# Optimization experiments

Measured on AMD Instinct MI355X. Metric: run time of the kernel, lower is better.

## Reference

```python
"""Hybrid bidirectional encoder trunk (Hymba-style parallel head groups).

Each layer: h = RMSNorm(x); one combined input projection whose columns are
partitioned between a multi-head latent attention group (DeepSeek-V3 style,
low-rank q / kv compression, decoupled rotary key, bidirectional) and a
bidirectional Mamba-2 SSD group (grouped B/C, centred depthwise conv on x/B/C,
forward + backward chunked scans with separate decay parameters, gated RMSNorm
with SiLU gate). Group outputs are concatenated and passed through one output
projection, added to the residual. Then RMSNorm -> gated MLP with a centred
depthwise conv (width 3) on the gate branch before SiLU -> residual add.
A final RMSNorm closes the trunk.

Inputs:  x_prompt (BATCH, SEQ, D_MODEL), x_sample (DEC_BATCH, DEC_SEQ, D_MODEL),
         per-layer weights stacked on a leading DEPTH axis.
Outputs: (y_prompt (BATCH, SEQ, D_MODEL), y_sample (DEC_BATCH, DEC_SEQ, D_MODEL)).
"""
import jax, jax.numpy as jnp
from jax import lax
import numpy as np

D_MODEL = 1024
BATCH = 32
SEQ = 2048
DEPTH = 1
DEC_BATCH = 1
DEC_SEQ = 16384

MLA_HEADS = 16
QK_NOPE = 64
QK_ROPE = 32
V_HEAD = 64
Q_LORA = 384
KV_LORA = 256
MLA_WIDTH = MLA_HEADS * V_HEAD
ROPE_THETA = 10000.0
Q_BLOCK = 128
SSM_HEADS = 16
SSM_HEAD_DIM = 64
D_SSM = SSM_HEADS * SSM_HEAD_DIM
SSM_GROUPS = 2
D_STATE = 64
SSM_CONV = 3
CHUNK = 128
D_XBC = D_SSM + 2 * SSM_GROUPS * D_STATE
MIX_WIDTH = MLA_WIDTH + D_SSM
D_IN = Q_LORA + (KV_LORA + QK_ROPE) + D_SSM + D_XBC + 2 * SSM_HEADS
SPLITS = (Q_LORA,
          Q_LORA + KV_LORA + QK_ROPE,
          Q_LORA + KV_LORA + QK_ROPE + D_SSM,
          Q_LORA + KV_LORA + QK_ROPE + D_SSM + D_XBC)
D_FF = 2816
FFN_CONV = 3
EPS = 1e-6


def rmsnorm(x, w):
    xf = x.astype(jnp.float32)
    y = xf * lax.rsqrt(jnp.mean(xf * xf, axis=-1, keepdims=True) + EPS)
    return (y * w.astype(jnp.float32)).astype(x.dtype)


def dwconv_centred(x, w, b):
    K = w.shape[0]
    p = K // 2
    L = x.shape[1]
    xp = jnp.pad(x, ((0, 0), (p, p), (0, 0)))
    y = xp[:, 0:L] * w[0]
    for k in range(1, K):
        y = y + xp[:, k:k + L] * w[k]
    return y + b


def rope_tables(L):
    inv = ROPE_THETA ** (-jnp.arange(0, QK_ROPE, 2, dtype=jnp.float32) / QK_ROPE)
    ang = jnp.arange(L, dtype=jnp.float32)[:, None] * inv[None, :]
    return jnp.cos(ang), jnp.sin(ang)


def apply_rope(x, cos, sin):
    x1, x2 = jnp.split(x, 2, axis=-1)
    return jnp.concatenate([x1 * cos - x2 * sin, x2 * cos + x1 * sin], axis=-1).astype(x.dtype)


def mla(q_lat, kv_lat, q_a_norm, kv_a_norm, w_q_b, w_kv_b):
    b, L, _ = q_lat.shape
    q = (rmsnorm(q_lat, q_a_norm) @ w_q_b).reshape(b, L, MLA_HEADS, QK_NOPE + QK_ROPE)
    c_kv, k_rope = kv_lat[..., :KV_LORA], kv_lat[..., KV_LORA:]
    kv = (rmsnorm(c_kv, kv_a_norm) @ w_kv_b).reshape(b, L, MLA_HEADS, QK_NOPE + V_HEAD)
    k_nope, v = kv[..., :QK_NOPE], kv[..., QK_NOPE:]
    cos, sin = rope_tables(L)
    q_nope = q[..., :QK_NOPE]
    q_rope = apply_rope(q[..., QK_NOPE:], cos[:, None, :], sin[:, None, :])
    k_rope = apply_rope(k_rope, cos, sin)
    scale = (QK_NOPE + QK_ROPE) ** -0.5
    nb = L // Q_BLOCK

    def blocks(t):
        return jnp.moveaxis(t.reshape(b, nb, Q_BLOCK, *t.shape[2:]), 1, 0)

    def attend(qs):
        qn, qr = qs
        s = (jnp.einsum('bqhd,bkhd->bhqk', qn, k_nope, preferred_element_type=jnp.float32)
             + jnp.einsum('bqhr,bkr->bhqk', qr, k_rope, preferred_element_type=jnp.float32))
        p = jax.nn.softmax(s * scale, axis=-1)
        return jnp.einsum('bhqk,bkhv->bqhv', p.astype(v.dtype), v)

    o = lax.map(attend, (blocks(q_nope), blocks(q_rope)))
    return jnp.moveaxis(o, 0, 1).reshape(b, L, MLA_WIDTH)


def ssd_chunked(x, dt, A, Bm, Cm):
    b, L, H, P = x.shape
    G, N = Bm.shape[2], Bm.shape[3]
    hg = H // G
    c = L // CHUNK
    f32 = jnp.float32
    xf = x.astype(f32).reshape(b, c, CHUNK, G, hg, P)
    dtc = dt.reshape(b, c, CHUNK, G, hg)
    Bc = Bm.astype(f32).reshape(b, c, CHUNK, G, N)
    Cc = Cm.astype(f32).reshape(b, c, CHUNK, G, N)
    xdt = xf * dtc[..., None]
    acs = jnp.cumsum(dtc * A.reshape(G, hg), axis=2)
    acs_t = jnp.moveaxis(acs, 2, -1)
    seg = acs_t[..., :, None] - acs_t[..., None, :]
    lower = jnp.tril(jnp.ones((CHUNK, CHUNK), dtype=bool))
    Lm = jnp.exp(jnp.where(lower, seg, -jnp.inf))
    CB = jnp.einsum('bctgn,bcsgn->bcgts', Cc, Bc)
    y_diag = jnp.einsum('bcgts,bcghts,bcsghp->bctghp', CB, Lm, xdt)
    decay_to_end = jnp.exp(acs[:, :, -1:] - acs)
    states = jnp.einsum('bcsgn,bcsgh,bcsghp->bcghpn', Bc, decay_to_end, xdt)
    chunk_decay = jnp.exp(acs[:, :, -1])

    def step(h, inp):
        s_k, d_k = inp
        return h * d_k[..., None, None] + s_k, h

    h0 = jnp.zeros((b, G, hg, P, N), f32)
    _, h_prev = lax.scan(step, h0, (jnp.moveaxis(states, 1, 0), jnp.moveaxis(chunk_decay, 1, 0)))
    h_prev = jnp.moveaxis(h_prev, 0, 1)
    y_off = jnp.einsum('bctgn,bcghpn,bctgh->bctghp', Cc, h_prev, jnp.exp(acs))
    return (y_diag + y_off).reshape(b, L, H, P)


def ssd_mixer(z, xbc, dt_raw, conv_w, conv_b, dt_bias_f, dt_bias_b, a_log_f, a_log_b, d_skip, ssm_norm):
    b, L, _ = z.shape
    f32 = jnp.float32
    GN = SSM_GROUPS * D_STATE
    xbc = jax.nn.silu(dwconv_centred(xbc, conv_w, conv_b))
    xs = xbc[..., :D_SSM].reshape(b, L, SSM_HEADS, SSM_HEAD_DIM)
    Bm = xbc[..., D_SSM:D_SSM + GN].reshape(b, L, SSM_GROUPS, D_STATE)
    Cm = xbc[..., D_SSM + GN:].reshape(b, L, SSM_GROUPS, D_STATE)
    dt_f = jax.nn.softplus(dt_raw[..., :SSM_HEADS].astype(f32) + dt_bias_f.astype(f32))
    dt_b = jax.nn.softplus(dt_raw[..., SSM_HEADS:].astype(f32) + dt_bias_b.astype(f32))
    A_f = -jnp.exp(a_log_f.astype(f32))
    A_b = -jnp.exp(a_log_b.astype(f32))
    flip = lambda t: jnp.flip(t, axis=1)
    y_f = ssd_chunked(xs, dt_f, A_f, Bm, Cm)
    y_b = flip(ssd_chunked(flip(xs), flip(dt_b), A_b, flip(Bm), flip(Cm)))
    y = y_f + y_b + xs.astype(f32) * d_skip.astype(f32)[:, None]
    y = y.reshape(b, L, D_SSM).astype(z.dtype) * jax.nn.silu(z)
    gs = D_SSM // SSM_GROUPS
    y = rmsnorm(y.reshape(b, L, SSM_GROUPS, gs), ssm_norm.reshape(SSM_GROUPS, gs))
    return y.reshape(b, L, D_SSM)


def conv_ffn(h, w_gate, w_up, conv_w, conv_b, w_down):
    g = dwconv_centred(h @ w_gate, conv_w, conv_b)
    return (jax.nn.silu(g) * (h @ w_up)) @ w_down


def encoder(x, norm1, w_in, q_a_norm, kv_a_norm, w_q_b, w_kv_b, conv_w, conv_b,
            dt_bias_f, dt_bias_b, a_log_f, a_log_b, d_skip, ssm_norm, w_out,
            norm2, w_gate, w_up, ffn_conv_w, ffn_conv_b, w_down, final_norm):
    for l in range(DEPTH):
        h = rmsnorm(x, norm1[l])
        proj = h @ w_in[l]
        q_lat, kv_lat, z, xbc, dt_raw = jnp.split(proj, SPLITS, axis=-1)
        attn = mla(q_lat, kv_lat, q_a_norm[l], kv_a_norm[l], w_q_b[l], w_kv_b[l])
        ssm = ssd_mixer(z, xbc, dt_raw, conv_w[l], conv_b[l], dt_bias_f[l], dt_bias_b[l],
                        a_log_f[l], a_log_b[l], d_skip[l], ssm_norm[l])
        x = x + jnp.concatenate([attn, ssm], axis=-1) @ w_out[l]
        x = x + conv_ffn(rmsnorm(x, norm2[l]), w_gate[l], w_up[l], ffn_conv_w[l], ffn_conv_b[l], w_down[l])
    return rmsnorm(x, final_norm)


def setup_inputs(seed: int = 0) -> dict:
    key = jax.random.key(seed)
    ks = jax.random.split(key, 24)
    f32 = jnp.float32
    nrm = lambda k, shape, fan_in: jax.random.normal(k, shape, f32) * (fan_in ** -0.5)
    gain = lambda k, shape: 1.0 + 0.01 * jax.random.normal(k, shape, f32)
    dt0 = jnp.exp(jax.random.uniform(ks[10], (DEPTH, SSM_HEADS), f32, np.log(1e-3), np.log(1e-1)))
    dt1 = jnp.exp(jax.random.uniform(ks[11], (DEPTH, SSM_HEADS), f32, np.log(1e-3), np.log(1e-1)))
    inv_softplus = lambda d: d + jnp.log(-jnp.expm1(-d))
    return {
        "x_prompt": jax.random.normal(ks[0], (BATCH, SEQ, D_MODEL), f32),
        "x_sample": jax.random.normal(ks[1], (DEC_BATCH, DEC_SEQ, D_MODEL), f32),
        "norm1": gain(ks[2], (DEPTH, D_MODEL)),
        "w_in": nrm(ks[3], (DEPTH, D_MODEL, D_IN), D_MODEL),
        "q_a_norm": gain(ks[4], (DEPTH, Q_LORA)),
        "kv_a_norm": gain(ks[5], (DEPTH, KV_LORA)),
        "w_q_b": nrm(ks[6], (DEPTH, Q_LORA, MLA_HEADS * (QK_NOPE + QK_ROPE)), Q_LORA),
        "w_kv_b": nrm(ks[7], (DEPTH, KV_LORA, MLA_HEADS * (QK_NOPE + V_HEAD)), KV_LORA),
        "conv_w": nrm(ks[8], (DEPTH, SSM_CONV, D_XBC), SSM_CONV),
        "conv_b": 0.01 * jax.random.normal(ks[9], (DEPTH, D_XBC), f32),
        "dt_bias_f": inv_softplus(dt0),
        "dt_bias_b": inv_softplus(dt1),
        "a_log_f": jnp.log(jax.random.uniform(ks[12], (DEPTH, SSM_HEADS), f32, 1.0, 16.0)),
        "a_log_b": jnp.log(jax.random.uniform(ks[13], (DEPTH, SSM_HEADS), f32, 1.0, 16.0)),
        "d_skip": gain(ks[14], (DEPTH, SSM_HEADS)),
        "ssm_norm": gain(ks[15], (DEPTH, D_SSM)),
        "w_out": nrm(ks[16], (DEPTH, MIX_WIDTH, D_MODEL), MIX_WIDTH),
        "norm2": gain(ks[17], (DEPTH, D_MODEL)),
        "w_gate": nrm(ks[18], (DEPTH, D_MODEL, D_FF), D_MODEL),
        "w_up": nrm(ks[19], (DEPTH, D_MODEL, D_FF), D_MODEL),
        "ffn_conv_w": nrm(ks[20], (DEPTH, FFN_CONV, D_FF), FFN_CONV),
        "ffn_conv_b": 0.01 * jax.random.normal(ks[21], (DEPTH, D_FF), f32),
        "w_down": nrm(ks[22], (DEPTH, D_FF, D_MODEL), D_FF),
        "final_norm": gain(ks[23], (D_MODEL,)),
    }


def reference(x_prompt, x_sample, norm1, w_in, q_a_norm, kv_a_norm, w_q_b, w_kv_b, conv_w, conv_b,
              dt_bias_f, dt_bias_b, a_log_f, a_log_b, d_skip, ssm_norm, w_out,
              norm2, w_gate, w_up, ffn_conv_w, ffn_conv_b, w_down, final_norm):
    y_prompt = encoder(x_prompt, norm1, w_in, q_a_norm, kv_a_norm, w_q_b, w_kv_b, conv_w, conv_b,
                       dt_bias_f, dt_bias_b, a_log_f, a_log_b, d_skip, ssm_norm, w_out,
                       norm2, w_gate, w_up, ffn_conv_w, ffn_conv_b, w_down, final_norm)
    y_sample = encoder(x_sample, norm1, w_in, q_a_norm, kv_a_norm, w_q_b, w_kv_b, conv_w, conv_b,
                       dt_bias_f, dt_bias_b, a_log_f, a_log_b, d_skip, ssm_norm, w_out,
                       norm2, w_gate, w_up, ffn_conv_w, ffn_conv_b, w_down, final_norm)
    return (y_prompt, y_sample)
```

## Files before the change

kernel.hip:

```cpp
#include <hip/hip_runtime.h>
#include <hip/hip_cooperative_groups.h>
#include <cstdio>
#include <cstdint>
namespace cg = cooperative_groups;
namespace pg8 {
#define PG8_LAS __attribute__((address_space(3)))
typedef unsigned short bf16_t;
typedef short bf16x8 __attribute__((ext_vector_type(8)));
typedef float f32x4 __attribute__((ext_vector_type(4)));
typedef unsigned u32x4 __attribute__((ext_vector_type(4)));
constexpr int BM = 256, BK = 64, HALF = 128, HTB = HALF * BK * 2  , STAGE_BYTES = 8 * HTB, NXCD = 8, WGM = 8;
__host__ __device__ __forceinline__ int lds_byte(int r, int c) { const int st = (r >> 4) * 2 + (c >> 5), rr = r & 15, cc = c & 31, ob = rr * 64 + cc * 2; return st * 1024 + (ob ^ (((ob >> 9) & 1) << 5)); }
__host__ __device__ __forceinline__ void stage_rc(int b, int& R, int& C) { const int st = b / 1024, sb = b % 1024, swz = sb ^ (((sb >> 9) & 1) << 5); R = (st >> 1) * 16 + swz / 64; C = (st & 1) * 32 + (swz % 64) / 2; }
__host__ __device__ __forceinline__ int perm32(int rho) { const int n = rho >> 4, i = rho & 15; return 8 * (i >> 2) + 4 * n + (i & 3); }
struct Unit { int pm, pn; };
struct Gemm { const bf16_t* A; const bf16_t* Bt; int M, N, K, lda; };
struct StaticOrder {
    int nM, nN, nwg, G, c;
    __host__ __device__ void init(int M, int N, int G_, int c_) { nM = M / BM; nN = N / BM; nwg = nM * nN; G = G_; c = c_; }
    __host__ __device__ bool next(int i, Unit& u) const {
        const long L = (long)i * G + c; if (L >= nwg) return false;
        int wgid = (int)L; { const int q = nwg / NXCD, r = nwg % NXCD, xcd = wgid % NXCD, off = wgid / NXCD; wgid = (xcd < r ? xcd * (q + 1) : r * (q + 1) + (xcd - r) * q) + off; }
        const int nig = WGM * nN, gid = wgid / nig, fm = gid * WGM, gsz = (nM - fm) < WGM ? (nM - fm) : WGM;
        u.pm = fm + ((wgid % nig) % gsz); u.pn = (wgid % nig) / gsz; return true;
// ... 6 lines not shown
    int tid_ = threadIdx.x; asm volatile("" : "+v"(tid_)); const int tid = tid_, wid = __builtin_amdgcn_readfirstlane(tid >> 6), lane = tid & 63, wr = wid >> 2, wc = wid & 3, fr = lane & 15, fq = lane >> 4;
    const int K = g.K, nt = K / BK;
    unsigned voffA[2], voffB[2];
#pragma unroll
    for (int i = 0; i < 2; ++i) { int R, C; stage_rc(tid * 16 + i * 8192, R, C); const int Rb = Epi::PERM ? ((R & ~31) + perm32(R & 31)) : R;
        voffA[i] = (unsigned)(R * g.lda + C) * 2u; voffB[i] = (unsigned)(Rb * K + C) * 2u; }
    const size_t kstep = (size_t)(BK * 2);
    const size_t hstepB = (size_t)HALF * K * 2, hstepA = (size_t)HALF * g.lda * 2;
    const size_t tstepA = 2 * hstepA, tstepB = 2 * hstepB;
    const unsigned ldsw = (unsigned)wid * 1024u;
    const int aoff = lds_byte(wr * 64 + fr, fq * 8), boff = lds_byte(wc * 32 + fr, fq * 8);
#define PG8_SA(b, h) (((b) * 2 + (h)) * HTB)
#define PG8_SB(b, h) ((4 + (b) * 2 + (h)) * HTB)
#define PG8_STAGE(bufoff, gbase, voff) do { _Pragma("unroll") for (int _i = 0; _i < 2; ++_i) \
        __builtin_amdgcn_global_load_lds((const unsigned*)((const char*)(gbase) + (voff)[_i]), (PG8_LAS unsigned*)(lds + (bufoff) + ldsw + _i * 8192), 16, 0, 0); } while (0)
#define PG8_LDA(dst, b, h) do { _Pragma("unroll") for (int m = 0; m < 4; ++m) _Pragma("unroll") for (int k = 0; k < 2; ++k) dst[m][k] = *(const PG8_LAS bf16x8*)(lds + PG8_SA(b, h) + aoff + m * 2048 + k * 1024); } while (0)
#define PG8_LDB(dst, b, h) do { _Pragma("unroll") for (int n = 0; n < 2; ++n) _Pragma("unroll") for (int k = 0; k < 2; ++k) dst[n][k] = *(const PG8_LAS bf16x8*)(lds + PG8_SB(b, h) + boff + n * 2048 + k * 1024); } while (0)
#define PG8_MMA(ai, bj, At, Bt) do { __builtin_amdgcn_s_setprio(1); _Pragma("unroll") for (int m = 0; m < 4; ++m) _Pragma("unroll") for (int n = 0; n < 2; ++n) _Pragma("unroll") for (int k = 0; k < 2; ++k) \
        acc[ai][bj][m][n] = __builtin_amdgcn_mfma_f32_16x16x32_bf16(Bt[n][k], At[m][k], acc[ai][bj][m][n], 0, 0, 0); __builtin_amdgcn_s_setprio(0); } while (0)
#define PG8_WAIT_V(n) asm volatile("s_waitcnt vmcnt(" #n ")" ::: "memory")
#define PG8_WAIT_L(n) asm volatile("s_waitcnt lgkmcnt(" #n ")" ::: "memory")
#define PG8_BAR __builtin_amdgcn_s_barrier()
#define PG8_SCHED __builtin_amdgcn_sched_barrier(0)
    Unit cur, nxt; int ui = 0;
    if (!S.next(0, cur)) return;
    f32x4 acc[2][2][4][2];
#pragma unroll
    for (int a = 0; a < 2; ++a)
#pragma unroll
        for (int b = 0; b < 2; ++b)
#pragma unroll
            for (int m = 0; m < 4; ++m)
#pragma unroll
                for (int n = 0; n < 2; ++n) acc[a][b][m][n] = (f32x4){0.f, 0.f, 0.f, 0.f};
    bf16x8 At[4][2], B0[2][2], B1[2][2];
    const char* cA = (const char*)g.A + (size_t)cur.pm * tstepA; const char* cB = (const char*)g.Bt + (size_t)cur.pn * tstepB;
    S.a_ready(cur);
    if constexpr (SP2) {
        PG8_STAGE(PG8_SB(0, 0), cB, voffB); PG8_STAGE(PG8_SB(0, 1), cB + hstepB, voffB); PG8_STAGE(PG8_SA(0, 0), cA, voffA); PG8_STAGE(PG8_SA(0, 1), cA + hstepA, voffA);
        if (wr == 1) PG8_BAR;
        PG8_WAIT_V(2); PG8_BAR;
        PG8_STAGE(PG8_SB(1, 0), cB + kstep, voffB); PG8_STAGE(PG8_SA(1, 0), cA + kstep, voffA); PG8_STAGE(PG8_SB(1, 1), cB + hstepB + kstep, voffB);
        PG8_WAIT_V(6); PG8_BAR;
    } else {
        PG8_STAGE(PG8_SB(0, 0), cB, voffB); PG8_STAGE(PG8_SA(0, 0), cA, voffA); PG8_STAGE(PG8_SB(0, 1), cB + hstepB, voffB); PG8_STAGE(PG8_SA(0, 1), cA + hstepA, voffA);
        if (wr == 1) PG8_BAR;
        PG8_WAIT_V(4); PG8_BAR;
        PG8_STAGE(PG8_SB(1, 0), cB + kstep, voffB); PG8_STAGE(PG8_SA(1, 0), cA + kstep, voffA); PG8_STAGE(PG8_SB(1, 1), cB + hstepB + kstep, voffB);
        PG8_WAIT_V(6); PG8_BAR;
    }
    for (;;) {
        const bool has_next = S.next(ui + 1, nxt);
        const char* nA = has_next ? (const char*)g.A + (size_t)nxt.pm * tstepA : cA; const char* nB = has_next ? (const char*)g.Bt + (size_t)nxt.pn * tstepB : cB;
        for (int t = 0; t < nt; t += 2) {
            const bool last = (t == nt - 2);
            const char* a1 = cA + (size_t)(t + 1) * kstep;
            const char* a2 = last ? nA : cA + (size_t)(t + 2) * kstep; const char* b2 = last ? nB : cB + (size_t)(t + 2) * kstep;
            const char* a3 = a2 + kstep; const char* b3 = b2 + kstep;
            if (last && has_next) S.a_ready(nxt);
            if constexpr (SP2) {
            PG8_LDB(B0, 0, 0); PG8_LDB(B1, 0, 1); PG8_SCHED; PG8_LDA(At, 0, 0); PG8_STAGE(PG8_SA(1, 1), a1 + hstepA, voffA);
            PG8_WAIT_V(8); PG8_WAIT_L(0); PG8_BAR; PG8_MMA(0, 0, At, B0); PG8_MMA(0, 1, At, B1); PG8_BAR; PG8_SCHED;
            PG8_LDA(At, 0, 1); PG8_STAGE(PG8_SB(0, 0), b2, voffB); PG8_STAGE(PG8_SB(0, 1), b2 + hstepB, voffB); PG8_STAGE(PG8_SA(0, 0), a2, voffA);
            PG8_WAIT_V(8); PG8_WAIT_L(0); PG8_BAR; PG8_MMA(1, 0, At, B0); PG8_MMA(1, 1, At, B1); PG8_BAR; PG8_SCHED;
            PG8_LDB(B0, 1, 0); PG8_LDB(B1, 1, 1); PG8_SCHED; PG8_LDA(At, 1, 0); PG8_STAGE(PG8_SA(0, 1), a2 + hstepA, voffA);
            PG8_WAIT_V(8); PG8_WAIT_L(0); PG8_BAR; PG8_MMA(0, 0, At, B0); PG8_MMA(0, 1, At, B1); PG8_BAR; PG8_SCHED;
            PG8_LDA(At, 1, 1); PG8_STAGE(PG8_SB(1, 0), b3, voffB); PG8_STAGE(PG8_SB(1, 1), b3 + hstepB, voffB); PG8_STAGE(PG8_SA(1, 0), a3, voffA);
            PG8_WAIT_V(8); PG8_WAIT_L(0); PG8_BAR; PG8_MMA(1, 0, At, B0); PG8_MMA(1, 1, At, B1); PG8_BAR; PG8_SCHED;
            } else {
            PG8_LDB(B0, 0, 0); PG8_SCHED; PG8_LDA(At, 0, 0); PG8_STAGE(PG8_SA(1, 1), a1 + hstepA, voffA);
            PG8_WAIT_L(8); PG8_BAR; PG8_WAIT_L(0); PG8_MMA(0, 0, At, B0); PG8_BAR; PG8_SCHED;
            PG8_LDB(B1, 0, 1); PG8_STAGE(PG8_SB(0, 0), b2, voffB);
            PG8_BAR; PG8_WAIT_L(0); PG8_MMA(0, 1, At, B1); PG8_BAR;
            PG8_LDA(At, 0, 1); PG8_STAGE(PG8_SA(0, 0), a2, voffA);
            PG8_BAR; PG8_WAIT_L(0); PG8_MMA(1, 0, At, B0); PG8_BAR; PG8_SCHED;
            PG8_STAGE(PG8_SB(0, 1), b2 + hstepB, voffB);
            PG8_WAIT_V(6); PG8_BAR; PG8_MMA(1, 1, At, B1); PG8_BAR;
            PG8_LDB(B0, 1, 0); PG8_SCHED; PG8_LDA(At, 1, 0); PG8_STAGE(PG8_SA(0, 1), a2 + hstepA, voffA);
            PG8_WAIT_L(8); PG8_BAR; PG8_WAIT_L(0); PG8_MMA(0, 0, At, B0); PG8_BAR; PG8_SCHED;
            PG8_LDB(B1, 1, 1); PG8_STAGE(PG8_SB(1, 0), b3, voffB);
            PG8_BAR; PG8_WAIT_L(0); PG8_MMA(0, 1, At, B1); PG8_BAR;
            PG8_LDA(At, 1, 1); PG8_STAGE(PG8_SA(1, 0), a3, voffA);
            PG8_BAR; PG8_WAIT_L(0); PG8_MMA(1, 0, At, B0); PG8_BAR; PG8_SCHED;
            PG8_STAGE(PG8_SB(1, 1), b3 + hstepB, voffB);
            PG8_WAIT_V(6); PG8_BAR; PG8_MMA(1, 1, At, B1); PG8_BAR;
            }
        }
        if constexpr (ALIGN_EPI) { if (wr == 0) PG8_BAR; }
        if constexpr (!Epi::AFTER_DRAIN) { E(acc, cur, wr, wc, fr, fq); S.done(cur); }
        if (!has_next) break;
#pragma unroll
        for (int a = 0; a < 2; ++a)
#pragma unroll
            for (int b = 0; b < 2; ++b)
#pragma unroll
                for (int m = 0; m < 4; ++m)
#pragma unroll
                    for (int n = 0; n < 2; ++n) acc[a][b][m][n] = (f32x4){0.f, 0.f, 0.f, 0.f};
        cur = nxt; cA = nA; cB = nB; ++ui;
        if constexpr (ALIGN_EPI) { if (wr == 1) PG8_BAR; }
    }
    PG8_WAIT_V(0);
    if constexpr (!ALIGN_EPI) { if (wr == 0) PG8_BAR; }
    PG8_BAR;
    if constexpr (Epi::AFTER_DRAIN) { E.fused(acc, cur, wr, wc, fr, fq, lds, wid, lane); S.done(cur); }
#undef PG8_SA
#undef PG8_SB
#undef PG8_STAGE
#undef PG8_LDA
#undef PG8_LDB
#undef PG8_MMA
#undef PG8_WAIT_V
#undef PG8_WAIT_L
#undef PG8_BAR
#undef PG8_SCHED
}
}

#define DI __device__ __forceinline__
#define LAS __attribute__((address_space(3)))
typedef unsigned short bf16_t;
typedef unsigned char uchar;
typedef short bf16x8 __attribute__((ext_vector_type(8)));
typedef short s16x4 __attribute__((ext_vector_type(4)));
typedef float f32x4 __attribute__((ext_vector_type(4)));
typedef float f32x16 __attribute__((ext_vector_type(16)));
typedef unsigned u32x4 __attribute__((ext_vector_type(4)));
typedef unsigned u32x2 __attribute__((ext_vector_type(2)));
typedef float f32x2_t __attribute__((ext_vector_type(2)));
typedef __bf16 bf16x2_t __attribute__((ext_vector_type(2)));

constexpr int T = 81920, TP = 65536, DM = 1024;
constexpr int LP = 2048, LS = 16384;
constexpr int DIN = 3008, DINP = 3072;
constexpr int NQ = 1536, NKV = 2048, NLAT = 768, NXBC = 1280;
constexpr int DFF = 2816, NGU = 5632;
constexpr float EPS = 1e-6f;
constexpr float QSCALE = 0.10206207261596575f * 1.4426950408889634f;
constexpr int CH0_ROWS = 49152, CH1_ROWS = 32768;

constexpr size_t MiB = 1u << 20;
constexpr size_t WS_WIN = 0, WS_WQB = 6 * MiB, WS_WKVB = 8 * MiB, WS_WOUT = 9 * MiB, WS_WGU = 13 * MiB, WS_WDN = 24 * MiB;
constexpr size_t WS_TAB = 30 * MiB;
constexpr size_t WS_H = 32 * MiB;
constexpr size_t WS_XBC = 192 * MiB;
constexpr size_t WS_MIX = 32 * MiB;
constexpr size_t WS_Z = 392 * MiB;
constexpr size_t WS_LAT = 552 * MiB;
constexpr size_t WS_DT = 672 * MiB;
constexpr size_t WS_XBC2 = 682 * MiB;
constexpr size_t WS_KV = 682 * MiB;
constexpr size_t WS_X1B = 352 * MiB;
constexpr size_t WS_SS = 1004 * MiB;
constexpr size_t WS_G = 32 * MiB;
constexpr size_t WS_U = 512 * MiB;
static_assert(WS_XBC2 + (size_t)T * NXBC * 2 <= WS_SS && WS_KV + (size_t)T * NKV * 2 <= WS_SS, "ws map");
static_assert(WS_G + (size_t)CH0_ROWS * DFF * 2 <= WS_X1B && WS_X1B + (size_t)T * DM * 2 <= WS_U && WS_U + (size_t)CH0_ROWS * DFF * 2 <= WS_SS, "ws map 2");
static_assert(WS_MIX + (size_t)T * 2048 * 2 <= WS_X1B, "ws map 3");

struct Params {
    const float *xp, *xs, *norm1, *w_in, *q_a_norm, *kv_a_norm, *w_q_b, *w_kv_b, *conv_w, *conv_b, *dt_bias_f, *dt_bias_b, *a_log_f, *a_log_b,
        *d_skip, *ssm_norm, *w_out, *norm2, *w_gate, *w_up, *ffn_conv_w, *ffn_conv_b, *w_down, *final_norm;
    float* out; uchar* ws;
};

DI float bf2f(bf16_t v) { return __uint_as_float((unsigned)v << 16); }
DI unsigned pk2(float lo, float hi) { f32x2_t v = {lo, hi}; bf16x2_t b = __builtin_convertvector(v, bf16x2_t); return __builtin_bit_cast(unsigned, b); }
DI void unpack8(const u32x4 w, float (&f)[8]) {
#pragma unroll
    for (int i = 0; i < 4; ++i) { f[2 * i] = __uint_as_float(w[i] << 16); f[2 * i + 1] = __uint_as_float(w[i] & 0xffff0000u); }
}
DI u32x4 pack8(const float (&f)[8]) { u32x4 w; w.x = pk2(f[0], f[1]); w.y = pk2(f[2], f[3]); w.z = pk2(f[4], f[5]); w.w = pk2(f[6], f[7]); return w; }
DI float wave_sum(float v) {
#pragma unroll
    for (int o = 1; o < 64; o <<= 1) v += __shfl_xor(v, o);
    return v;
}
DI const float* xrow(const Params& P, int row) { return row < TP ? P.xp + (size_t)row * DM : P.xs + (size_t)(row - TP) * DM; }
DI int posof(int row) { return row < TP ? (row & (LP - 1)) : row - TP; }
DI int lenof(int row) { return row < TP ? LP : LS; }
DI float silu(float v) { return v / (1.f + __expf(-v)); }

#define EPI_LOOP_BEGIN \
    _Pragma("unroll") for (int ai = 0; ai < 2; ++ai) _Pragma("unroll") for (int m = 0; m < 4; ++m) { const int row = u.pm * 256 + ai * 128 + wr * 64 + m * 16 + fr; \
    _Pragma("unroll") for (int bj = 0; bj < 2; ++bj) { const f32x4 v0 = acc[ai][bj][m][0], v1 = acc[ai][bj][m][1];
#define EPI_LOOP_END } }

struct EpiIn {
    static constexpr bool PERM = true, AFTER_DRAIN = false;
    bf16_t *z, *xbc, *lat; float* dt;
    DI void operator()(const f32x4 (&acc)[2][2][4][2], const pg8::Unit& u, int wr, int wc, int fr, int fq) const {
        bf16_t* base; int ld, colt;
        if (u.pn < 4) { base = z; ld = DM; colt = u.pn * 256; } else if (u.pn < 9) { base = xbc; ld = NXBC; colt = (u.pn - 4) * 256; } else { base = lat; ld = NLAT; colt = (u.pn - 9) * 256; }
        const int col0 = colt + wc * 32 + 8 * fq;
        EPI_LOOP_BEGIN
            u32x4 w; w.x = pk2(v0[0], v0[1]); w.y = pk2(v0[2], v0[3]); w.z = pk2(v1[0], v1[1]); w.w = pk2(v1[2], v1[3]);
            *(u32x4*)(base + (size_t)row * ld + col0 + bj * 128) = w;
            if (u.pn == 11 && bj == 1 && wc == 1) { float* d = dt + (size_t)row * 32 + 8 * fq; *(f32x4*)d = v0; *(f32x4*)(d + 4) = v1; }
        EPI_LOOP_END
    }
};
struct EpiPlain {
    static constexpr bool PERM = true, AFTER_DRAIN = false;
    bf16_t* o; int ld; float sc;
    DI void operator()(const f32x4 (&acc)[2][2][4][2], const pg8::Unit& u, int wr, int wc, int fr, int fq) const {
        const int col0 = u.pn * 256 + wc * 32 + 8 * fq;
        EPI_LOOP_BEGIN
            u32x4 w; w.x = pk2(v0[0] * sc, v0[1] * sc); w.y = pk2(v0[2] * sc, v0[3] * sc); w.z = pk2(v1[0] * sc, v1[1] * sc); w.w = pk2(v1[2] * sc, v1[3] * sc);
            *(u32x4*)(o + (size_t)row * ld + col0 + bj * 128) = w;
        EPI_LOOP_END
    }
};
struct EpiRes {
    static constexpr bool PERM = true, AFTER_DRAIN = false;
    const float* resp; const float* ress; float* xo; bf16_t* xb; float* ss; int row_off;
    DI void operator()(const f32x4 (&acc)[2][2][4][2], const pg8::Unit& u, int wr, int wc, int fr, int fq) const {
        const int col0 = u.pn * 256 + wc * 32 + 8 * fq;
#pragma unroll
        for (int ai = 0; ai < 2; ++ai)
#pragma unroll
            for (int m = 0; m < 4; ++m) {
                const int row = row_off + u.pm * 256 + ai * 128 + wr * 64 + m * 16 + fr;
                const float* rp = (row < TP ? resp + (size_t)row * DM : ress + (size_t)(row - TP) * DM) + col0;
                float s = 0.f;
#pragma unroll
                for (int bj = 0; bj < 2; ++bj) {
                    const f32x4 r0 = *(const f32x4*)(rp + bj * 128), r1 = *(const f32x4*)(rp + bj * 128 + 4);
                    const f32x4 a = acc[ai][bj][m][0] + r0, b = acc[ai][bj][m][1] + r1;
                    float* op = xo + (size_t)row * DM + col0 + bj * 128;
                    *(f32x4*)op = a; *(f32x4*)(op + 4) = b;
                    if (xb) { u32x4 w; w.x = pk2(a[0], a[1]); w.y = pk2(a[2], a[3]); w.z = pk2(b[0], b[1]); w.w = pk2(b[2], b[3]); *(u32x4*)(xb + (size_t)row * DM + col0 + bj * 128) = w; }
                    s += (a[0] * a[0] + a[1] * a[1]) + (a[2] * a[2] + a[3] * a[3]) + (b[0] * b[0] + b[1] * b[1]) + (b[2] * b[2] + b[3] * b[3]);
                }
                s += __shfl_xor(s, 16); s += __shfl_xor(s, 32);
                if (fq == 0) atomicAdd(ss + row, s);
            }
    }
};
struct EpiGU {
    static constexpr bool PERM = true, AFTER_DRAIN = false;
    bf16_t *g, *uo; const float* ss; int row_off;
    DI void operator()(const f32x4 (&acc)[2][2][4][2], const pg8::Unit& u, int wr, int wc, int fr, int fq) const {
        const int col0 = u.pn * 128 + wc * 32 + 8 * fq;
#pragma unroll
        for (int ai = 0; ai < 2; ++ai)
#pragma unroll
            for (int m = 0; m < 4; ++m) {
                const int lrow = u.pm * 256 + ai * 128 + wr * 64 + m * 16 + fr;
                const float rs = rsqrtf(ss[row_off + lrow] * (1.f / DM) + EPS);
#pragma unroll
                for (int bj = 0; bj < 2; ++bj) {
                    const f32x4 a = acc[ai][bj][m][0] * rs, b = acc[ai][bj][m][1] * rs;
                    u32x4 w; w.x = pk2(a[0], a[1]); w.y = pk2(a[2], a[3]); w.z = pk2(b[0], b[1]); w.w = pk2(b[2], b[3]);
                    *(u32x4*)((bj == 0 ? g : uo) + (size_t)lrow * DFF + col0) = w;
                }
            }
    }
};

template <class F> DI void transpose_item(const float* W, int K, int N, bf16_t* WT, LAS float* scr, int item, int lane, F destrow, const float* kscale) {
    const int nblk = N / 32, kb = item / nblk, nb = item % nblk, k0 = 64 * kb, n0 = 32 * nb;
#pragma unroll 8
    for (int i = 0; i < 32; ++i) { const int kk = 2 * i + (lane >> 5); float w = W[(size_t)(k0 + kk) * N + n0 + (lane & 31)]; if (kscale) w *= kscale[k0 + kk]; scr[kk * 33 + (lane & 31)] = w; }
    asm volatile("s_waitcnt lgkmcnt(0)" ::: "memory");
    const int c = lane & 7;
#pragma unroll
    for (int j = 0; j < 4; ++j) { const int n = (lane >> 3) + 8 * j; const LAS float* s = scr + (8 * c) * 33 + n;
        u32x4 o; o.x = pk2(s[0 * 33], s[1 * 33]); o.y = pk2(s[2 * 33], s[3 * 33]); o.z = pk2(s[4 * 33], s[5 * 33]); o.w = pk2(s[6 * 33], s[7 * 33]);
        *(u32x4*)(WT + (size_t)destrow(n0 + n) * K + k0 + 8 * c) = o; }
    asm volatile("s_waitcnt lgkmcnt(0)" ::: "memory");
}
struct DestIn { DI int operator()(int c) const { return c < 672 ? 2304 + c : (c < 1696 ? c - 672 : (c < 2976 ? 1024 + (c - 1696) : 2304 + 672 + (c - 2976))); } };
struct DestQb { DI int operator()(int c) const { const int h = c / 96, j = c % 96; if (j < 64) return h * 64 + j; const int i = j - 64; return 1024 + h * 32 + (i < 16 ? 2 * i : 2 * (i - 16) + 1); } };
struct DestKvb { DI int operator()(int c) const { const int h = c >> 7, j = c & 127; return j < 64 ? h * 64 + j : 1024 + h * 64 + (j - 64); } };
struct DestId { DI int operator()(int c) const { return c; } };
struct DestGate { DI int operator()(int c) const { return 256 * (c >> 7) + (c & 127); } };
struct DestUp { DI int operator()(int c) const { return 256 * (c >> 7) + 128 + (c & 127); } };

DI void p0_prologue(const Params& P, LAS uchar* lds) {
    const int tid = threadIdx.x, lane = tid & 63, wave = tid >> 6, G = gridDim.x;
    const int gw = blockIdx.x * 8 + wave, NGW = G * 8;
    const int gt = blockIdx.x * 512 + tid, NGT = G * 512;
    LAS float* scr = (LAS float*)(lds + wave * 16384);
    bf16_t* Win = (bf16_t*)(P.ws + WS_WIN); bf16_t* Wqb = (bf16_t*)(P.ws + WS_WQB); bf16_t* Wkvb = (bf16_t*)(P.ws + WS_WKVB);
    bf16_t* Wout = (bf16_t*)(P.ws + WS_WOUT); bf16_t* Wgu = (bf16_t*)(P.ws + WS_WGU); bf16_t* Wdn = (bf16_t*)(P.ws + WS_WDN);
    constexpr int I_IN = 16 * 94, I_QB = 6 * 48, I_KVB = 4 * 64, I_OUT = 32 * 32, I_G = 16 * 88, I_DN = 44 * 32;
    constexpr int NITEMS = I_IN + I_QB + I_KVB + I_OUT + 2 * I_G + I_DN;
    for (int it = gw; it < NITEMS; it += NGW) {
        int r = it;
        if (r < I_IN) { transpose_item(P.w_in, 1024, DIN, Win, scr, r, lane, DestIn(), nullptr); continue; } r -= I_IN;
        if (r < I_QB) { transpose_item(P.w_q_b, 384, NQ, Wqb, scr, r, lane, DestQb(), nullptr); continue; } r -= I_QB;
        if (r < I_KVB) { transpose_item(P.w_kv_b, 256, NKV, Wkvb, scr, r, lane, DestKvb(), nullptr); continue; } r -= I_KVB;
        if (r < I_OUT) { transpose_item(P.w_out, 2048, DM, Wout, scr, r, lane, DestId(), nullptr); continue; } r -= I_OUT;
        if (r < I_G) { transpose_item(P.w_gate, 1024, DFF, Wgu, scr, r, lane, DestGate(), P.norm2); continue; } r -= I_G;
        if (r < I_G) { transpose_item(P.w_up, 1024, DFF, Wgu, scr, r, lane, DestUp(), P.norm2); continue; } r -= I_G;
        transpose_item(P.w_down, DFF, DM, Wdn, scr, r, lane, DestId(), nullptr);
    }
    for (int i = gt; i < 64 * 1024 / 8; i += NGT) *(u32x4*)(Win + (size_t)3008 * 1024 + (size_t)i * 8) = (u32x4){0u, 0u, 0u, 0u};
    float* tab = (float*)(P.ws + WS_TAB);
    for (int i = gt; i < LS * 16; i += NGT) { const int pos = i >> 4, k = i & 15; const float inv = powf(10000.0f, -(float)(2 * k) / 32.0f); const float ang = (float)pos * inv; float s, c; sincosf(ang, &s, &c); tab[2 * i] = c; tab[2 * i + 1] = s; }
    float* ss = (float*)(P.ws + WS_SS);
    for (int i = gt; i < 2 * T; i += NGT) ss[i] = 0.f;
    bf16_t* hb = (bf16_t*)(P.ws + WS_H);
    for (int row = gw; row < T; row += NGW) {
        const f32x4* xr = (const f32x4*)xrow(P, row) + lane;
        f32x4 v[4]; float s = 0.f;
// ... 270 lines not shown
                    const int p0 = 32 * pb + 8 * gq + 4 * hi;
                    const u32x2 zw = *(const u32x2*)(zb + (size_t)row * DM + cbase + p0);
                    const float z0 = __uint_as_float(zw.x << 16), z1 = __uint_as_float(zw.x & 0xffff0000u), z2 = __uint_as_float(zw.y << 16), z3 = __uint_as_float(zw.y & 0xffff0000u);
                    float v0 = acc[pb][4 * gq] * silu(z0), v1 = acc[pb][4 * gq + 1] * silu(z1), v2 = acc[pb][4 * gq + 2] * silu(z2), v3 = acc[pb][4 * gq + 3] * silu(z3);
                    acc[pb][4 * gq] = v0; acc[pb][4 * gq + 1] = v1; acc[pb][4 * gq + 2] = v2; acc[pb][4 * gq + 3] = v3;
                    ssum += (v0 * v0 + v1 * v1) + (v2 * v2 + v3 * v3);
                }
            ssum += __shfl_xor(ssum, 32);
            LAS float* rd = red + (tb & 1) * 256;
            if (hi == 0) rd[wave * 32 + r32] = ssum;
            __syncthreads();
            float tot = 0.f;
#pragma unroll
            for (int w = 0; w < 8; ++w) tot += rd[w * 32 + r32];
            const float rs = rsqrtf(tot * (1.f / 512.f) + EPS);
#pragma unroll
            for (int pb = 0; pb < 2; ++pb)
#pragma unroll
                for (int gq = 0; gq < 4; ++gq) {
                    const int p0 = 32 * pb + 8 * gq + 4 * hi;
                    const f32x4 nw = *(const f32x4*)(P.ssm_norm + cbase + p0);
                    u32x2 o; o.x = pk2(acc[pb][4 * gq] * rs * nw[0], acc[pb][4 * gq + 1] * rs * nw[1]); o.y = pk2(acc[pb][4 * gq + 2] * rs * nw[2], acc[pb][4 * gq + 3] * rs * nw[3]);
                    *(u32x2*)(mix + (size_t)row * 2048 + 1024 + cbase + p0) = o;
                }
        }
    }
}

constexpr int KROW = 208, VROW = 192, KTILE = 64 * KROW, VTILE = 64 * VROW;
DI void attn_unit(const Params& P, LAS uchar* lds, int rowbase, int L, int h, int qb) {
    const int tid = threadIdx.x, lane = tid & 63, wid = tid >> 6, r32 = lane & 31, hi = lane >> 5;
    const bf16_t* qbuf = (const bf16_t*)P.out; const bf16_t* kvb = (const bf16_t*)(P.ws + WS_KV); const bf16_t* lat = (const bf16_t*)(P.ws + WS_LAT);
    bf16_t* mix = (bf16_t*)(P.ws + WS_MIX);
    const int qrow = rowbase + qb * 256 + wid * 32 + r32;
    bf16x8 qf[6];
    { const bf16_t* Qg = qbuf + (size_t)qrow * NQ;
#pragma unroll
      for (int ks = 0; ks < 4; ++ks) qf[ks] = *(const bf16x8*)(Qg + h * 64 + ks * 16 + hi * 8);
#pragma unroll
      for (int ks = 0; ks < 2; ++ks) { float f[8], o[8]; unpack8(*(const u32x4*)(Qg + 1024 + h * 32 + ks * 16 + hi * 8), f);
          const float* tp = (const float*)(P.ws + WS_TAB) + ((size_t)(qrow - rowbase) * 16 + 8 * ks + 4 * hi) * 2;
          const f32x4 c0 = *(const f32x4*)tp, c1 = *(const f32x4*)(tp + 4);
          o[0] = f[0] * c0[0] - f[1] * c0[1]; o[1] = f[1] * c0[0] + f[0] * c0[1]; o[2] = f[2] * c0[2] - f[3] * c0[3]; o[3] = f[3] * c0[2] + f[2] * c0[3];
          o[4] = f[4] * c1[0] - f[5] * c1[1]; o[5] = f[5] * c1[0] + f[4] * c1[1]; o[6] = f[6] * c1[2] - f[7] * c1[3]; o[7] = f[7] * c1[2] + f[6] * c1[3];
          qf[4 + ks] = __builtin_bit_cast(bf16x8, pack8(o)); } }
    LAS uchar* Kb0 = lds; LAS uchar* Vb0 = lds + 2 * KTILE;
    const int skey = tid >> 3, sch = tid & 7, rkey = (tid >> 2) & 63, rch = tid & 3;
    const bf16_t* kn_src = kvb + (size_t)(rowbase + skey) * NKV + h * 64 + sch * 8;
    const bf16_t* v_src = kn_src + 1024;
    const bf16_t* kr_src = lat + (size_t)(rowbase + rkey) * NLAT + 640 + rch * 8;
    u32x4 rkn, rv, rkr;
    rkn = *(const u32x4*)kn_src; rv = *(const u32x4*)v_src; if (tid < 256) rkr = *(const u32x4*)kr_src;
    *(LAS u32x4*)(Kb0 + skey * KROW + sch * 16) = rkn; *(LAS u32x4*)(Vb0 + skey * VROW + sch * 16) = rv; if (tid < 256) *(LAS u32x4*)(Kb0 + rkey * KROW + 128 + rch * 16) = rkr;
    __syncthreads();
    float mrun = -1e30f, lrun = 0.f; f32x16 o0, o1;
#pragma unroll
    for (int r = 0; r < 16; ++r) { o0[r] = 0.f; o1[r] = 0.f; }
    const int NT = L / 64;
    const int i16 = lane & 15, qq = i16 >> 2, pp = i16 & 3, blk = (lane >> 4) & 1;
    const int vtr_off = (4 * hi + qq) * VROW + (16 * blk + 4 * pp) * 2;
    for (int kt = 0; kt < NT; ++kt) {
        const int cur = kt & 1;
        if (kt + 1 < NT) { const size_t adv = (size_t)(kt + 1) * 64; rkn = *(const u32x4*)(kn_src + adv * NKV); rv = *(const u32x4*)(v_src + adv * NKV); if (tid < 256) rkr = *(const u32x4*)(kr_src + adv * NLAT); }
        const LAS uchar* Kb = Kb0 + cur * KTILE; const LAS uchar* Vb = Vb0 + cur * VTILE;
        f32x16 p0, p1;
#pragma unroll
        for (int r = 0; r < 16; ++r) { p0[r] = 0.f; p1[r] = 0.f; }
#pragma unroll
        for (int ks = 0; ks < 6; ++ks) {
            const bf16x8 k0 = *(const LAS bf16x8*)(Kb + r32 * KROW + ks * 32 + hi * 16);
            const bf16x8 k1 = *(const LAS bf16x8*)(Kb + (32 + r32) * KROW + ks * 32 + hi * 16);
            p0 = __builtin_amdgcn_mfma_f32_32x32x16_bf16(k0, qf[ks], p0, 0, 0, 0);
            p1 = __builtin_amdgcn_mfma_f32_32x32x16_bf16(k1, qf[ks], p1, 0, 0, 0);
        }
        float mx = fmaxf(p0[0], p1[0]);
#pragma unroll
        for (int r = 1; r < 16; ++r) mx = fmaxf(mx, fmaxf(p0[r], p1[r]));
        mx = fmaxf(mx, __shfl_xor(mx, 32));
        const float mnew = fmaxf(mrun, mx);
        if (__any(mnew > mrun)) { const float al = __builtin_amdgcn_exp2f(mrun - mnew); lrun *= al;
#pragma unroll
            for (int r = 0; r < 16; ++r) { o0[r] *= al; o1[r] *= al; } }
        mrun = mnew;
        float ls = 0.f;
#pragma unroll
        for (int r = 0; r < 16; ++r) { p0[r] = __builtin_amdgcn_exp2f(p0[r] - mnew); p1[r] = __builtin_amdgcn_exp2f(p1[r] - mnew); ls += p0[r] + p1[r]; }
        lrun += ls;
#pragma unroll
        for (int s = 0; s < 4; ++s) {
            u32x4 pw;
            if (s == 0) { pw.x = pk2(p0[0], p0[1]); pw.y = pk2(p0[2], p0[3]); pw.z = pk2(p0[4], p0[5]); pw.w = pk2(p0[6], p0[7]); }
            else if (s == 1) { pw.x = pk2(p0[8], p0[9]); pw.y = pk2(p0[10], p0[11]); pw.z = pk2(p0[12], p0[13]); pw.w = pk2(p0[14], p0[15]); }
            else if (s == 2) { pw.x = pk2(p1[0], p1[1]); pw.y = pk2(p1[2], p1[3]); pw.z = pk2(p1[4], p1[5]); pw.w = pk2(p1[6], p1[7]); }
            else { pw.x = pk2(p1[8], p1[9]); pw.y = pk2(p1[10], p1[11]); pw.z = pk2(p1[12], p1[13]); pw.w = pk2(p1[14], p1[15]); }
            const bf16x8 pb = __builtin_bit_cast(bf16x8, pw);
#pragma unroll
            for (int db = 0; db < 2; ++db) {
                const LAS uchar* vp = Vb + vtr_off + s * 16 * VROW + db * 64;
                const s16x4 lo = __builtin_bit_cast(s16x4, __builtin_amdgcn_ds_read_tr16_b64_v4i16((LAS s16x4*)vp));
                const s16x4 hh = __builtin_bit_cast(s16x4, __builtin_amdgcn_ds_read_tr16_b64_v4i16((LAS s16x4*)(vp + 8 * VROW)));
                const bf16x8 va = __builtin_shufflevector(lo, hh, 0, 1, 2, 3, 4, 5, 6, 7);
                if (db == 0) o0 = __builtin_amdgcn_mfma_f32_32x32x16_bf16(va, pb, o0, 0, 0, 0);
                else o1 = __builtin_amdgcn_mfma_f32_32x32x16_bf16(va, pb, o1, 0, 0, 0);
            }
        }
        if (kt + 1 < NT) { LAS uchar* Kn = Kb0 + (cur ^ 1) * KTILE; LAS uchar* Vn = Vb0 + (cur ^ 1) * VTILE;
            *(LAS u32x4*)(Kn + skey * KROW + sch * 16) = rkn; *(LAS u32x4*)(Vn + skey * VROW + sch * 16) = rv; if (tid < 256) *(LAS u32x4*)(Kn + rkey * KROW + 128 + rch * 16) = rkr; }
        __syncthreads();
    }
    const float ltot = lrun + __shfl_xor(lrun, 32); const float inv = 1.f / ltot;
    bf16_t* op = mix + (size_t)qrow * 2048 + h * 64 + 4 * hi;
#pragma unroll
    for (int g = 0; g < 4; ++g) {
        u32x2 w0, w1;
        w0.x = pk2(o0[4 * g] * inv, o0[4 * g + 1] * inv); w0.y = pk2(o0[4 * g + 2] * inv, o0[4 * g + 3] * inv);
        w1.x = pk2(o1[4 * g] * inv, o1[4 * g + 1] * inv); w1.y = pk2(o1[4 * g + 2] * inv, o1[4 * g + 3] * inv);
        *(u32x2*)(op + 8 * g) = w0; *(u32x2*)(op + 32 + 8 * g) = w1;
    }
}
DI void p5_attention(const Params& P, LAS uchar* lds) {
    const int G = gridDim.x, bx = blockIdx.x; const int vcu = (G % 8 == 0) ? (bx % 8) * (G / 8) + bx / 8 : bx;
    const int perS = (1024 + G - 1) / G, perP = (4096 + G - 1) / G;
    for (int i = 0; i < perS; ++i) { const int s = vcu * perS + i; if (s < 1024) attn_unit(P, lds, TP, LS, s >> 6, s & 63); }
    for (int i = 0; i < perP; ++i) { const int s = vcu * perP + i; if (s < 4096) { const int b = s >> 7, rem = s & 127; attn_unit(P, lds, b * LP, LP, rem >> 3, rem & 7); } }
}

DI void p8_act(const Params& P, int rows, int row_off) {
    const int gt = blockIdx.x * 512 + threadIdx.x, NGT = gridDim.x * 512;
    const bf16_t* g = (const bf16_t*)(P.ws + WS_G); bf16_t* uo = (bf16_t*)(P.ws + WS_U);
    for (int idx = gt; idx < rows * 352; idx += NGT) {
        const int lrow = idx / 352, c0 = (idx - lrow * 352) * 8; const int row = row_off + lrow; const int pos = posof(row), L = lenof(row);
        float cur[8], prv[8], nxt[8], uu[8];
        unpack8(*(const u32x4*)(g + (size_t)lrow * DFF + c0), cur); unpack8(*(const u32x4*)(uo + (size_t)lrow * DFF + c0), uu);
        if (pos > 0) unpack8(*(const u32x4*)(g + (size_t)(lrow - 1) * DFF + c0), prv); else {
#pragma unroll
            for (int j = 0; j < 8; ++j) prv[j] = 0.f; }
        if (pos < L - 1) unpack8(*(const u32x4*)(g + (size_t)(lrow + 1) * DFF + c0), nxt); else {
#pragma unroll
            for (int j = 0; j < 8; ++j) nxt[j] = 0.f; }
        float o[8];
#pragma unroll
        for (int j = 0; j < 8; ++j) { const float v = P.ffn_conv_w[c0 + j] * prv[j] + P.ffn_conv_w[DFF + c0 + j] * cur[j] + P.ffn_conv_w[2 * DFF + c0 + j] * nxt[j] + P.ffn_conv_b[c0 + j]; o[j] = silu(v) * uu[j]; }
        *(u32x4*)(uo + (size_t)lrow * DFF + c0) = pack8(o);
    }
}
DI void p_final(const Params& P) {
    const int gt = blockIdx.x * 512 + threadIdx.x, NGT = gridDim.x * 512;
    const float* ss2 = (const float*)(P.ws + WS_SS) + T;
    for (int idx = gt; idx < T * 256; idx += NGT) { const int row = idx >> 8, c4 = idx & 255;
        const float rs = rsqrtf(ss2[row] * (1.f / DM) + EPS); const f32x4 w = ((const f32x4*)P.final_norm)[c4];
        f32x4 v = ((f32x4*)P.out)[idx]; v = v * rs * w; ((f32x4*)P.out)[idx] = v; }
}

constexpr int LDS_BYTES = 147456;
template <class Epi> DI void run_gemm(LAS uchar* lds, const bf16_t* A, int lda, const bf16_t* Bt, int M, int N, int K, const Epi& E) {
    pg8::Gemm g{A, Bt, M, N, K, lda}; pg8::StaticOrder S; S.init(M, N, (int)gridDim.x, (int)blockIdx.x);
    pg8::gemm_phase<Epi, pg8::StaticOrder, true, true>(lds, g, S, E);
}
__global__ void __launch_bounds__(512, 2) mega(Params P) {
    extern __shared__ __attribute__((aligned(16))) uchar lds_[];
    LAS uchar* lds = (LAS uchar*)lds_;
    cg::grid_group grid = cg::this_grid();
    uchar* ws = P.ws;
    bf16_t* lat = (bf16_t*)(ws + WS_LAT); float* ss = (float*)(ws + WS_SS);
    p0_prologue(P, lds);
    grid.sync();
    { EpiIn E{(bf16_t*)(ws + WS_Z), (bf16_t*)(ws + WS_XBC), lat, (float*)(ws + WS_DT)};
      run_gemm(lds, (const bf16_t*)(ws + WS_H), DM, (const bf16_t*)(ws + WS_WIN), T, DINP, DM, E); }
    grid.sync();
    p2_prep(P);
    grid.sync();
    p3_s1_states(P, lds);
    grid.sync();
    p3_s2_scan(P);
    grid.sync();
    p3_s3_output(P, lds);
    grid.sync();
    { EpiPlain E{(bf16_t*)P.out, NQ, QSCALE};
      run_gemm(lds, lat, NLAT, (const bf16_t*)(ws + WS_WQB), T, NQ, 384, E); }
    __syncthreads();
    { EpiPlain E{(bf16_t*)(ws + WS_KV), NKV, 1.0f};
      run_gemm(lds, lat + 384, NLAT, (const bf16_t*)(ws + WS_WKVB), T, NKV, 256, E); }
    grid.sync();
    p5_attention(P, lds);
    grid.sync();
    { EpiRes E{P.xp, P.xs, P.out, (bf16_t*)(ws + WS_X1B), ss, 0};
      run_gemm(lds, (const bf16_t*)(ws + WS_MIX), 2048, (const bf16_t*)(ws + WS_WOUT), T, DM, 2048, E); }
    grid.sync();
#pragma unroll 1
    for (int ch = 0; ch < 2; ++ch) {
        const int r0 = ch == 0 ? 0 : CH0_ROWS, rows = ch == 0 ? CH0_ROWS : CH1_ROWS;
        { EpiGU E{(bf16_t*)(ws + WS_G), (bf16_t*)(ws + WS_U), ss, r0};
          run_gemm(lds, (const bf16_t*)(ws + WS_X1B) + (size_t)r0 * DM, DM, (const bf16_t*)(ws + WS_WGU), rows, NGU, DM, E); }
        grid.sync();
        p8_act(P, rows, r0);
        grid.sync();
        { EpiRes E{P.out, P.out + (size_t)TP * DM, P.out, nullptr, ss + T, r0};
          run_gemm(lds, (const bf16_t*)(ws + WS_U), DFF, (const bf16_t*)(ws + WS_WDN), rows, DM, DFF, E); }
        grid.sync();
    }
    p_final(P);
}

extern "C" void kernel_launch(void* const* d_in, const int* in_sizes, int n_in, void* d_out, int out_size, void* d_ws, size_t ws_size, hipStream_t stream) {
    static int grid = 0;
    if (grid == 0) {
        int dev = 0, cus = 0, per_cu = 0;
        hipGetDevice(&dev); hipDeviceGetAttribute(&cus, hipDeviceAttributeMultiprocessorCount, dev);
        hipFuncSetAttribute((const void*)mega, hipFuncAttributeMaxDynamicSharedMemorySize, LDS_BYTES);
        if (hipOccupancyMaxActiveBlocksPerMultiprocessor(&per_cu, (const void*)mega, 512, LDS_BYTES) != hipSuccess || per_cu < 1) per_cu = 1;
        (void)hipGetLastError();
        grid = cus * per_cu;
        if (ws_size < 1020 * MiB) fprintf(stderr, "kernel_launch: workspace too small: %zu\n", ws_size);
    }
    Params p{};
    const float** pf = (const float**)&p;
    for (int i = 0; i < 24; ++i) pf[i] = (const float*)d_in[i];
    p.out = (float*)d_out; p.ws = (uchar*)d_ws;
    void* args[] = {&p};
    hipError_t e = hipLaunchCooperativeKernel((const void*)mega, dim3(grid), dim3(512), args, LDS_BYTES, stream);
    if (e != hipSuccess) fprintf(stderr, "cooperative launch failed: %s (grid %d)\n", hipGetErrorString(e), grid);
}
```

Baseline: 7.709 ms.

## Replace cooperative grid.sync with hierarchical per-XCD atomic barrier

Swaps most grid-wide cooperative syncs for a custom two-level barrier. Blocks first arrive on a per-XCD counter, then one leader per XCD meets the others on a top-level counter. This is meant to cut cross-die atomic traffic and grid.sync overhead across the roughly dozen phase boundaries. It adds a memset of the barrier area per launch, spin-wait timeouts that could silently break synchronisation, and reliance on reading the hardware XCC id.

```diff
diff --git a/kernel.hip b/kernel.hip
--- a/kernel.hip
+++ b/kernel.hip
@@ -182,6 +182,7 @@
 constexpr size_t WS_KV = 682 * MiB;
 constexpr size_t WS_X1B = 352 * MiB;
 constexpr size_t WS_SS = 1004 * MiB;
+constexpr size_t WS_BAR = 1006 * MiB;
 constexpr size_t WS_G = 32 * MiB;
 constexpr size_t WS_U = 512 * MiB;
 static_assert(WS_XBC2 + (size_t)T * NXBC * 2 <= WS_SS && WS_KV + (size_t)T * NKV * 2 <= WS_SS, "ws map");
@@ -758,6 +759,74 @@
         f32x4 v = ((f32x4*)P.out)[idx]; v = v * rs * w; ((f32x4*)P.out)[idx] = v; }
 }
 
+#define XB_TMO      128
+#define XB_XCNT(j)  (256  + 64 * (j))
+#define XB_XSUB(j)  (1280 + 64 * (j))
+#define XB_XGEN(j)  (2304 + 64 * (j))
+#define XB_TOP      3328
+#define XB_TOPGEN   3392
+#define XCD_BAR_WORDS 3456
+#define XB_SPIN_CAP (1u << 18)
+
+__device__ __forceinline__ unsigned xb_ld(unsigned* p)              { return __hip_atomic_load(p, __ATOMIC_RELAXED, __HIP_MEMORY_SCOPE_AGENT); }
+__device__ __forceinline__ unsigned xb_add(unsigned* p, unsigned v) { return __hip_atomic_fetch_add(p, v, __ATOMIC_RELAXED, __HIP_MEMORY_SCOPE_AGENT); }
+__device__ __forceinline__ unsigned xb_xcc_id() { return (unsigned)__builtin_amdgcn_s_getreg((3 << 11) | 20) & 0xFu; }
+#define XB_SPIN(cond, bar) do { unsigned _sp = 0; while (cond) { __builtin_amdgcn_s_sleep(1); \
+    if ((++_sp & 255u) == 0u) { if (xb_ld(&(bar)[XB_TMO])) break; if (_sp > XB_SPIN_CAP) { atomicAdd(&(bar)[XB_TMO], 1u); break; } } } } while (0)
+
+struct XcdBarrier {
+    unsigned* bar; unsigned x;
+    volatile LAS unsigned* st;
+};
+
+__device__ __forceinline__ XcdBarrier xcd_barrier_post(unsigned* bar, volatile LAS unsigned* st) {
+    XcdBarrier b; b.bar = bar; b.x = xb_xcc_id(); b.st = st;
+    if (threadIdx.x == 0) (void)xb_add(&bar[XB_XCNT(b.x)], 1u);
+    return b;
+}
+__device__ __forceinline__ void xcd_barrier_complete(unsigned* bar, unsigned x, unsigned& nloc, unsigned& nx) {
+    const unsigned G = gridDim.x * gridDim.y * gridDim.z;
+    unsigned sum, cnt, mine, sp = 0u;
+    for (;;) {
+        sum = 0u; cnt = 0u; mine = 0u;
+#pragma unroll
+        for (unsigned j = 0; j < 16; ++j) { const unsigned c = xb_ld(&bar[XB_XCNT(j)]); sum += c; cnt += (c > 0u) ? 1u : 0u; mine = (j == x) ? c : mine; }
+        if (sum == G) break;
+        __builtin_amdgcn_s_sleep(1);
+        if ((++sp & 255u) == 0u) { if (xb_ld(&bar[XB_TMO])) break; if (sp > XB_SPIN_CAP) { atomicAdd(&bar[XB_TMO], 1u); break; } }
+    }
+    nloc = mine > 0u ? mine : 1u; nx = cnt > 0u ? cnt : 1u;
+}
+
+__device__ __forceinline__ void xcd_barrier(const XcdBarrier& b) {
+    asm volatile("s_waitcnt vmcnt(0)" ::: "memory");
+    __syncthreads();
+    if (threadIdx.x == 0) {
+        unsigned* bar = b.bar;
+        __builtin_amdgcn_s_waitcnt(0);
+        unsigned nloc = b.st[0], nx = b.st[1];
+        if (nloc == 0u) { xcd_barrier_complete(bar, b.x, nloc, nx); b.st[0] = nloc; b.st[1] = nx; }
+        const unsigned old = xb_add(&bar[XB_XSUB(b.x)], 1u);
+        const unsigned gen = old / nloc;
+        if (old + 1u == (gen + 1u) * nloc) {
+            __builtin_amdgcn_fence(__ATOMIC_RELEASE, "agent");
+            asm volatile("s_waitcnt vmcnt(0)" ::: "memory");
+            const unsigned og = xb_add(&bar[XB_TOP], 1u);
+            const unsigned tg = og / nx;
+            if (og + 1u == (tg + 1u) * nx) xb_add(&bar[XB_TOPGEN], 1u);
+            else XB_SPIN(xb_ld(&bar[XB_TOPGEN]) == tg, bar);
+            __builtin_amdgcn_fence(__ATOMIC_ACQUIRE, "agent");
+            xb_add(&bar[XB_XGEN(b.x)], 1u);
+            asm volatile("s_waitcnt vmcnt(0)" ::: "memory");
+        } else {
+            XB_SPIN(xb_ld(&bar[XB_XGEN(b.x)]) == gen, bar);
+            __builtin_amdgcn_fence(__ATOMIC_ACQUIRE, "agent");
+            asm volatile("s_waitcnt vmcnt(0)" ::: "memory");
+        }
+    }
+    __syncthreads();
+}
+
 constexpr int LDS_BYTES = 147456;
 template <class Epi> DI void run_gemm(LAS uchar* lds, const bf16_t* A, int lda, const bf16_t* Bt, int M, int N, int K, const Epi& E) {
     pg8::Gemm g{A, Bt, M, N, K, lda}; pg8::StaticOrder S; S.init(M, N, (int)gridDim.x, (int)blockIdx.x);
@@ -768,42 +837,46 @@
     LAS uchar* lds = (LAS uchar*)lds_;
     cg::grid_group grid = cg::this_grid();
     uchar* ws = P.ws;
+    volatile LAS unsigned* bst = (volatile LAS unsigned*)(lds + LDS_BYTES - 16);
+    if (threadIdx.x < 4) bst[threadIdx.x] = 0u;
+    __syncthreads();
+    const XcdBarrier bar = xcd_barrier_post((unsigned*)(ws + WS_BAR), bst);
     bf16_t* lat = (bf16_t*)(ws + WS_LAT); float* ss = (float*)(ws + WS_SS);
     p0_prologue(P, lds);
     grid.sync();
     { EpiIn E{(bf16_t*)(ws + WS_Z), (bf16_t*)(ws + WS_XBC), lat, (float*)(ws + WS_DT)};
       run_gemm(lds, (const bf16_t*)(ws + WS_H), DM, (const bf16_t*)(ws + WS_WIN), T, DINP, DM, E); }
-    grid.sync();
+    xcd_barrier(bar);
     p2_prep(P);
-    grid.sync();
+    xcd_barrier(bar);
     p3_s1_states(P, lds);
-    grid.sync();
+    xcd_barrier(bar);
     p3_s2_scan(P);
-    grid.sync();
+    xcd_barrier(bar);
     p3_s3_output(P, lds);
-    grid.sync();
+    xcd_barrier(bar);
     { EpiPlain E{(bf16_t*)P.out, NQ, QSCALE};
       run_gemm(lds, lat, NLAT, (const bf16_t*)(ws + WS_WQB), T, NQ, 384, E); }
     __syncthreads();
     { EpiPlain E{(bf16_t*)(ws + WS_KV), NKV, 1.0f};
       run_gemm(lds, lat + 384, NLAT, (const bf16_t*)(ws + WS_WKVB), T, NKV, 256, E); }
-    grid.sync();
+    xcd_barrier(bar);
     p5_attention(P, lds);
-    grid.sync();
+    xcd_barrier(bar);
     { EpiRes E{P.xp, P.xs, P.out, (bf16_t*)(ws + WS_X1B), ss, 0};
       run_gemm(lds, (const bf16_t*)(ws + WS_MIX), 2048, (const bf16_t*)(ws + WS_WOUT), T, DM, 2048, E); }
-    grid.sync();
+    xcd_barrier(bar);
 #pragma unroll 1
     for (int ch = 0; ch < 2; ++ch) {
         const int r0 = ch == 0 ? 0 : CH0_ROWS, rows = ch == 0 ? CH0_ROWS : CH1_ROWS;
         { EpiGU E{(bf16_t*)(ws + WS_G), (bf16_t*)(ws + WS_U), ss, r0};
           run_gemm(lds, (const bf16_t*)(ws + WS_X1B) + (size_t)r0 * DM, DM, (const bf16_t*)(ws + WS_WGU), rows, NGU, DM, E); }
-        grid.sync();
+        xcd_barrier(bar);
         p8_act(P, rows, r0);
-        grid.sync();
+        xcd_barrier(bar);
         { EpiRes E{P.out, P.out + (size_t)TP * DM, P.out, nullptr, ss + T, r0};
           run_gemm(lds, (const bf16_t*)(ws + WS_U), DFF, (const bf16_t*)(ws + WS_WDN), rows, DM, DFF, E); }
-        grid.sync();
+        xcd_barrier(bar);
     }
     p_final(P);
 }
@@ -819,6 +892,7 @@
         grid = cus * per_cu;
         if (ws_size < 1020 * MiB) fprintf(stderr, "kernel_launch: workspace too small: %zu\n", ws_size);
     }
+    (void)hipMemsetAsync((char*)d_ws + WS_BAR, 0, 16384, stream);
     Params p{};
     const float** pf = (const float**)&p;
     for (int i = 0; i < 24; ++i) pf[i] = (const float*)d_in[i];
```

New measurement: 7.503 ms. 1.03x faster.
